# Optimization experiments

Hardware: AMD Instinct MI355X
Metric: run time of the kernel (lower is better)

## Reference

```python
import jax, jax.numpy as jnp
from jax import lax

D_MODEL = 1024
BATCH = 32
SEQ = 256
DEPTH = 2
DEC_BATCH = 2
DEC_SEQ = 2048
PAST_LEN = 512

GRID_W = 64
HEAD_DIM = 64
GROUP_WIDTH = D_MODEL // 4
CONV_CH = GROUP_WIDTH
MLA_HEADS = GROUP_WIDTH // HEAD_DIM
MLA_NOPE = 64
MLA_ROPE = 32
MLA_V = GROUP_WIDTH // MLA_HEADS
MLA_Q_LORA = 192
MLA_KV_LORA = 128
GQA_HEADS = GROUP_WIDTH // HEAD_DIM
GQA_KV_HEADS = 2
SWA_HEADS = GROUP_WIDTH // HEAD_DIM
SWA_KV_HEADS = 2
WINDOW = 128
Q_BLOCK = 128
D_FF = 2816
ROPE_THETA = 10000.0
EPS = 1e-6
NEG_INF = -1e30
ATTN_SCALE = HEAD_DIM ** -0.5
MLA_SCALE = (MLA_NOPE + MLA_ROPE) ** -0.5
IN_SIZES = (3 * CONV_CH, MLA_Q_LORA, MLA_KV_LORA, MLA_ROPE, GQA_HEADS * HEAD_DIM,
            2 * GQA_KV_HEADS * HEAD_DIM, SWA_HEADS * HEAD_DIM, 2 * SWA_KV_HEADS * HEAD_DIM)
IN_COLS = sum(IN_SIZES)
IN_SPLITS = tuple(sum(IN_SIZES[:i + 1]) for i in range(len(IN_SIZES) - 1))


def rmsnorm(x, g):
    xf = x.astype(jnp.float32)
    y = xf * lax.rsqrt(jnp.mean(xf * xf, axis=-1, keepdims=True) + EPS)
    return (y * g.astype(jnp.float32)).astype(x.dtype)


def conv3(x, w):
    xp = jnp.pad(x, ((0, 0), (1, 1), (0, 0)))
    return xp[:, :-2] * w[0] + xp[:, 1:-1] * w[1] + xp[:, 2:] * w[2]


def axial_tables(T, dim):
    rows = T // GRID_W
    row = jnp.repeat(jnp.arange(rows, dtype=jnp.float32), GRID_W)
    col = jnp.tile(jnp.arange(GRID_W, dtype=jnp.float32), rows)
    half = dim // 2
    inv = jnp.power(ROPE_THETA, -jnp.arange(0, half, 2, dtype=jnp.float32) / half)
    ar = row[:, None] * inv
    ac = col[:, None] * inv
    return (jnp.cos(ar)[:, None, :], jnp.sin(ar)[:, None, :], jnp.cos(ac)[:, None, :], jnp.sin(ac)[:, None, :])


def rope_half(x, c, s):
    x1, x2 = jnp.split(x, 2, axis=-1)
    return jnp.concatenate([x1 * c - x2 * s, x2 * c + x1 * s], axis=-1)


def axial_rope(x, tables):
    cr, sr, cc, sc = tables
    xr, xc = jnp.split(x.astype(jnp.float32), 2, axis=-1)
    return jnp.concatenate([rope_half(xr, cr, sr), rope_half(xc, cc, sc)], axis=-1).astype(x.dtype)


def group_heads(q, kvh):
    B, T, H, d = q.shape
    return q.reshape(B, T, kvh, H // kvh, d)


def blocked_attention(qs, ks, vs, scale, sink=None):
    B, T, KVH, G, _ = qs[0].shape
    nb = T // Q_BLOCK
    qb = tuple(jnp.moveaxis(q.reshape(B, nb, Q_BLOCK, *q.shape[2:]), 1, 0) for q in qs)
    sizes = [k.shape[1] for k in ks]

    def one(qblk):
        logits = [jnp.einsum('bqkgd,bskd->bkgqs', qi, ki).astype(jnp.float32) * scale for qi, ki in zip(qblk, ks)]
        if sink is not None:
            logits.append(jnp.broadcast_to(sink.reshape(KVH, G)[None, :, :, None, None].astype(jnp.float32),
                                           (B, KVH, G, Q_BLOCK, 1)))
        p = jax.nn.softmax(jnp.concatenate(logits, axis=-1), axis=-1)
        outs = []
        off = 0
        for vi, n in zip(vs, sizes):
            outs.append(jnp.einsum('bkgqs,bskd->bqkgd', p[..., off:off + n].astype(vi.dtype), vi))
            off += n
        return sum(outs[1:], outs[0])

    o = lax.map(one, qb)
    return jnp.moveaxis(o, 0, 1).reshape(B, T, -1)


def windowed_attention(q, k, v, q_ctx, k_ctx, v_ctx, sink, scale):
    B, T, KVH, G, Dh = q.shape
    nb = T // Q_BLOCK
    W3 = 3 * Q_BLOCK

    def band(a):
        ab = jnp.pad(a, ((0, 0), (Q_BLOCK, Q_BLOCK), (0, 0), (0, 0))).reshape(B, nb + 2, Q_BLOCK, KVH, a.shape[-1])
        return jnp.concatenate([ab[:, :-2], ab[:, 1:-1], ab[:, 2:]], axis=2)

    kw, vw = band(k), band(v)
    qb = q.reshape(B, nb, Q_BLOCK, KVH, G, Dh)
    qcb = q_ctx.reshape(B, nb, Q_BLOCK, KVH, G, Dh)
    qpos = jnp.arange(nb)[:, None, None] * Q_BLOCK + jnp.arange(Q_BLOCK)[None, :, None]
    kpos = jnp.arange(nb)[:, None, None] * Q_BLOCK - Q_BLOCK + jnp.arange(W3)[None, None, :]
    valid = (jnp.abs(kpos - qpos) <= WINDOW) & (kpos >= 0) & (kpos < T)
    s_loc = jnp.einsum('bnqkgd,bnskd->bnkgqs', qb, kw).astype(jnp.float32) * scale
    s_loc = jnp.where(valid[None, :, None, None], s_loc, NEG_INF)
    s_ctx = jnp.einsum('bnqkgd,bskd->bnkgqs', qcb, k_ctx).astype(jnp.float32) * scale
    s_sink = jnp.broadcast_to(sink.reshape(KVH, G)[None, None, :, :, None, None].astype(jnp.float32),
                              (B, nb, KVH, G, Q_BLOCK, 1))
    p = jax.nn.softmax(jnp.concatenate([s_loc, s_ctx, s_sink], axis=-1), axis=-1)
    L = k_ctx.shape[1]
    out = (jnp.einsum('bnkgqs,bnskd->bnqkgd', p[..., :W3].astype(vw.dtype), vw)
           + jnp.einsum('bnkgqs,bskd->bnqkgd', p[..., W3:W3 + L].astype(v_ctx.dtype), v_ctx))
    return out.reshape(B, T, KVH * G * Dh)


def mla_kv(ckv, kpe, w_kv_b):
    B, S, _ = ckv.shape
    kv = (ckv @ w_kv_b).reshape(B, S, MLA_HEADS, MLA_NOPE + MLA_V)
    k_nope, v = jnp.split(kv, [MLA_NOPE], axis=-1)
    k = jnp.concatenate([k_nope, jnp.broadcast_to(kpe, (B, S, MLA_HEADS, MLA_ROPE)).astype(k_nope.dtype)], axis=-1)
    return k, v


def layer(x, cond, lp, cache=None, ropes=None):
    B, T, _ = x.shape
    mod = (jax.nn.silu(cond) @ lp['w_ada'] + lp['b_ada'])[:, None, :]
    sh1, sc1, g1, sh2, sc2, g2 = jnp.split(mod, 6, axis=-1)
    h = rmsnorm(x, lp['norm1']) * (1 + sc1) + sh1
    proj = h @ lp['w_in']
    pa, pcq, pckv, pkpe, pq_c, pkv_c, pq_d, pkv_d = jnp.split(proj, IN_SPLITS, axis=-1)
    xa, gb, gc = jnp.split(pa, 3, axis=-1)
    y_a = gb * conv3(gc * xa, lp['conv_a'])
    cq = rmsnorm(pcq, lp['mla_q_norm'])
    q = (cq @ lp['mla_wq_b']).reshape(B, T, MLA_HEADS, MLA_NOPE + MLA_ROPE)
    q_nope, q_pe = jnp.split(q, [MLA_NOPE], axis=-1)
    ckv = rmsnorm(pckv, lp['mla_kv_norm'])
    kpe = pkpe[:, :, None, :]
    qc = rmsnorm(pq_c.reshape(B, T, GQA_HEADS, HEAD_DIM), lp['gqa_q_norm'])
    kc, vc = jnp.split(pkv_c.reshape(B, T, 2 * GQA_KV_HEADS, HEAD_DIM), 2, axis=2)
    kc = rmsnorm(kc, lp['gqa_k_norm'])
    qd = pq_d.reshape(B, T, SWA_HEADS, HEAD_DIM)
    kd, vd = jnp.split(pkv_d.reshape(B, T, 2 * SWA_KV_HEADS, HEAD_DIM), 2, axis=2)
    q_mla_raw = jnp.concatenate([q_nope, q_pe], axis=-1)[:, :, :, None, :]
    if cache is None:
        k_m, v_m = mla_kv(ckv, kpe, lp['mla_wkv_b'])
        y_b = blocked_attention((q_mla_raw,), (k_m,), (v_m,), MLA_SCALE)
        y_c = blocked_attention((group_heads(qc, GQA_KV_HEADS),), (kc,), (vc,), ATTN_SCALE)
        y_d = blocked_attention((group_heads(qd, SWA_KV_HEADS),), (kd,), (vd,), ATTN_SCALE, lp['swa_sink'])
        new = (ckv, pkpe, kc, vc, kd, vd)
    else:
        ckv_x, kpe_x, kc_x, vc_x, kd_x, vd_x = cache
        rope64, rope32 = ropes
        q_mla_rot = jnp.concatenate([q_nope, axial_rope(q_pe, rope32)], axis=-1)[:, :, :, None, :]
        k_l, v_l = mla_kv(ckv, axial_rope(kpe, rope32), lp['mla_wkv_b'])
        k_x, v_x = mla_kv(ckv_x, kpe_x[:, :, None, :], lp['mla_wkv_b'])
        y_b = blocked_attention((q_mla_rot, q_mla_raw), (k_l, k_x), (v_l, v_x), MLA_SCALE)
        y_c = blocked_attention((group_heads(axial_rope(qc, rope64), GQA_KV_HEADS), group_heads(qc, GQA_KV_HEADS)),
                                (axial_rope(kc, rope64), kc_x), (vc, vc_x), ATTN_SCALE)
        y_d = windowed_attention(group_heads(axial_rope(qd, rope64), SWA_KV_HEADS), axial_rope(kd, rope64), vd,
                                 group_heads(qd, SWA_KV_HEADS), kd_x, vd_x, lp['swa_sink'], ATTN_SCALE)
        new = None
    y = jnp.concatenate([y_a, y_b, y_c, y_d], axis=-1) @ lp['w_out']
    x = x + g1 * y
    h = rmsnorm(x, lp['norm2']) * (1 + sc2) + sh2
    u = conv3(h @ lp['w_up'], lp['conv_ff'])
    ua, ub = jnp.split(u, 2, axis=-1)
    x = x + g2 * ((jax.nn.silu(ua) * ub) @ lp['w_down'])
    return x, new


def setup_inputs(seed: int = 0) -> dict:
    key = jax.random.key(seed)
    ks = iter(jax.random.split(key, 32))
    nrm = lambda shape, s: jax.random.normal(next(ks), shape, jnp.float32) * s
    gain = lambda shape: 1.0 + nrm(shape, 0.05)
    L = DEPTH
    return {
        'x_prompt': nrm((BATCH, SEQ, D_MODEL), 1.0),
        'x_sample': nrm((DEC_BATCH, DEC_SEQ, D_MODEL), 1.0),
        'cache_mla_ckv': nrm((DEC_BATCH, L, PAST_LEN, MLA_KV_LORA), 1.0),
        'cache_mla_kpe': nrm((DEC_BATCH, L, PAST_LEN, MLA_ROPE), 1.0),
        'cache_gqa_k': nrm((DEC_BATCH, L, PAST_LEN, GQA_KV_HEADS, HEAD_DIM), 1.0),
        'cache_gqa_v': nrm((DEC_BATCH, L, PAST_LEN, GQA_KV_HEADS, HEAD_DIM), 1.0),
        'cache_swa_k': nrm((DEC_BATCH, L, PAST_LEN, SWA_KV_HEADS, HEAD_DIM), 1.0),
        'cache_swa_v': nrm((DEC_BATCH, L, PAST_LEN, SWA_KV_HEADS, HEAD_DIM), 1.0),
        'c': nrm((DEC_BATCH, D_MODEL), 1.0),
        'c_ctx': nrm((D_MODEL,), 1.0),
        'w_ada': nrm((L, D_MODEL, 6 * D_MODEL), D_MODEL ** -0.5),
        'b_ada': nrm((L, 6 * D_MODEL), 0.01),
        'norm1': gain((L, D_MODEL)),
        'w_in': nrm((L, D_MODEL, IN_COLS), D_MODEL ** -0.5),
        'conv_a': nrm((L, 3, CONV_CH), 0.5),
        'mla_q_norm': gain((L, MLA_Q_LORA)),
        'mla_wq_b': nrm((L, MLA_Q_LORA, MLA_HEADS * (MLA_NOPE + MLA_ROPE)), MLA_Q_LORA ** -0.5),
        'mla_kv_norm': gain((L, MLA_KV_LORA)),
        'mla_wkv_b': nrm((L, MLA_KV_LORA, MLA_HEADS * (MLA_NOPE + MLA_V)), MLA_KV_LORA ** -0.5),
        'gqa_q_norm': gain((L, HEAD_DIM)),
        'gqa_k_norm': gain((L, HEAD_DIM)),
        'swa_sink': nrm((L, SWA_HEADS), 0.5),
        'w_out': nrm((L, D_MODEL, D_MODEL), D_MODEL ** -0.5),
        'norm2': gain((L, D_MODEL)),
        'w_up': nrm((L, D_MODEL, 2 * D_FF), D_MODEL ** -0.5),
        'conv_ff': nrm((L, 3, 2 * D_FF), 0.5),
        'w_down': nrm((L, D_FF, D_MODEL), D_FF ** -0.5),
        'final_norm': gain((D_MODEL,)),
    }


def reference(x_prompt, x_sample, cache_mla_ckv, cache_mla_kpe, cache_gqa_k, cache_gqa_v, cache_swa_k, cache_swa_v,
              c, c_ctx, w_ada, b_ada, norm1, w_in, conv_a, mla_q_norm, mla_wq_b, mla_kv_norm, mla_wkv_b,
              gqa_q_norm, gqa_k_norm, swa_sink, w_out, norm2, w_up, conv_ff, w_down, final_norm):
    T_lat = x_sample.shape[1]
    ropes = (axial_tables(T_lat, HEAD_DIM), axial_tables(T_lat, MLA_ROPE))
    xp, xs = x_prompt, x_sample
    states = []
    for l in range(DEPTH):
# ... rest of the reference not shown
```

## Files before the change

### kernel.hip

```cpp
#include <hip/hip_runtime.h>
#include <hip/hip_cooperative_groups.h>
#include <cstdio>
#include <cstdint>
namespace cg = cooperative_groups;

namespace pg8 {
#define PG8_LAS __attribute__((address_space(3)))
typedef unsigned short bf16_t;
typedef short bf16x8 __attribute__((ext_vector_type(8)));
typedef float f32x4 __attribute__((ext_vector_type(4)));
typedef unsigned u32x4 __attribute__((ext_vector_type(4)));
constexpr int BM = 256, BK = 64, HALF = 128, HTB = HALF * BK * 2, STAGE_BYTES = 8 * HTB, NXCD = 8, WGM = 8;

__host__ __device__ __forceinline__ int lds_byte(int r, int c) { const int st = (r >> 4) * 2 + (c >> 5), rr = r & 15, cc = c & 31, ob = rr * 64 + cc * 2; return st * 1024 + (ob ^ (((ob >> 9) & 1) << 5)); }
__host__ __device__ __forceinline__ void stage_rc(int b, int& R, int& C) { const int st = b / 1024, sb = b % 1024, swz = sb ^ (((sb >> 9) & 1) << 5); R = (st >> 1) * 16 + swz / 64; C = (st & 1) * 32 + (swz % 64) / 2; }
__host__ __device__ __forceinline__ int perm32(int rho) { const int n = rho >> 4, i = rho & 15; return 8 * (i >> 2) + 4 * n + (i & 3); }

struct Unit { int pm, pn; };
struct Gemm { const bf16_t* A; const bf16_t* Bt; int M, N, K; };

struct StaticOrder {
    int nM, nN, nwg, G, c;
    __host__ __device__ void init(int M, int N, int G_, int c_) { nM = M / BM; nN = N / BM; nwg = nM * nN; G = G_; c = c_; }
    __host__ __device__ bool next(int i, Unit& u) const {
        const long L = (long)i * G + c; if (L >= nwg) return false;
        int wgid = (int)L; { const int q = nwg / NXCD, r = nwg % NXCD, xcd = wgid % NXCD, off = wgid / NXCD; wgid = (xcd < r ? xcd * (q + 1) : r * (q + 1) + (xcd - r) * q) + off; }
        const int nig = WGM * nN, gid = wgid / nig, fm = gid * WGM, gsz = (nM - fm) < WGM ? (nM - fm) : WGM;
        u.pm = fm + ((wgid % nig) % gsz); u.pn = (wgid % nig) / gsz; return true;
    }
    __device__ __forceinline__ void a_ready(const Unit&) const {}
    __device__ __forceinline__ void done(const Unit&) const {}
};

__device__ __forceinline__ unsigned cvt_pk_bf16(float lo, float hi) { unsigned r; asm volatile("v_cvt_pk_bf16_f32 %0, %1, %2" : "=v"(r) : "v"(lo), "v"(hi)); return r; }

struct EpiBf16 {
    static constexpr bool PERM = true, AFTER_DRAIN = false;
    bf16_t* O; int ldc;
    __device__ __forceinline__ void operator()(const f32x4 (&acc)[2][2][4][2], const Unit& u, int wr, int wc, int fr, int fq) const {
        const int row0 = u.pm * BM + wr * 64 + fr; const int col0 = u.pn * BM + wc * 32 + 8 * fq;
#pragma unroll
        for (int ai = 0; ai < 2; ++ai)
#pragma unroll
            for (int m = 0; m < 4; ++m) { bf16_t* rowp = O + (size_t)(row0 + ai * HALF + m * 16) * ldc + col0;
#pragma unroll
                for (int bj = 0; bj < 2; ++bj) { const f32x4 v0 = acc[ai][bj][m][0], v1 = acc[ai][bj][m][1];
                    u32x4 w; w.x = cvt_pk_bf16(v0[0], v0[1]); w.y = cvt_pk_bf16(v0[2], v0[3]); w.z = cvt_pk_bf16(v1[0], v1[1]); w.w = cvt_pk_bf16(v1[2], v1[3]);
                    *(u32x4*)(rowp + bj * HALF) = w; } }
    }
};
struct EpiResid {
    static constexpr bool PERM = false, AFTER_DRAIN = false;
    const float* r0; const float* r1; float* out; const float* gate;
    __device__ __forceinline__ void operator()(const f32x4 (&acc)[2][2][4][2], const Unit& u, int wr, int wc, int fr, int fq) const {
        const int cnd = u.pm < 32 ? 0 : 1 + ((u.pm - 32) >> 3);
        const float* gp = gate + cnd * 6144;
        const int col0 = u.pn * BM + wc * 32 + 4 * fq;
        const int rowb = u.pm * BM + wr * 64 + fr;
        const float* rs = (u.pm < 32 ? r0 + (size_t)rowb * 1024 : r1 + (size_t)(rowb - 8192) * 1024) + col0;
        float* op = out + (size_t)rowb * 1024 + col0;
        f32x4 gv[2][2];
#pragma unroll
        for (int bj = 0; bj < 2; ++bj)
#pragma unroll
            for (int n = 0; n < 2; ++n) gv[bj][n] = *(const f32x4*)(gp + col0 + bj * HALF + n * 16);
        f32x4 xc[2][2], xn[2][2];
#pragma unroll
        for (int bj = 0; bj < 2; ++bj)
#pragma unroll
            for (int n = 0; n < 2; ++n) xc[bj][n] = *(const f32x4*)(rs + bj * HALF + n * 16);
#pragma unroll
        for (int it = 0; it < 8; ++it) { const int ai = it >> 2, m = it & 3; const size_t ro = (size_t)(ai * HALF + m * 16) * 1024;
            if (it < 7) { const int ai2 = (it + 1) >> 2, m2 = (it + 1) & 3; const size_t ro2 = (size_t)(ai2 * HALF + m2 * 16) * 1024;
#pragma unroll
                for (int bj = 0; bj < 2; ++bj)
#pragma unroll
                    for (int n = 0; n < 2; ++n) xn[bj][n] = *(const f32x4*)(rs + ro2 + bj * HALF + n * 16); }
#pragma unroll
            for (int bj = 0; bj < 2; ++bj)
#pragma unroll
                for (int n = 0; n < 2; ++n) *(f32x4*)(op + ro + bj * HALF + n * 16) = xc[bj][n] + gv[bj][n] * acc[ai][bj][m][n];
#pragma unroll
            for (int bj = 0; bj < 2; ++bj)
#pragma unroll
                for (int n = 0; n < 2; ++n) xc[bj][n] = xn[bj][n];
        }
    }
};

template <class Epi, class Sched, bool ALIGN_EPI = false, bool SP2 = false>
__device__ __forceinline__ void gemm_phase(PG8_LAS unsigned char* lds, const Gemm g, const Sched& S, const Epi& E, const int tid) {
    const int wid = __builtin_amdgcn_readfirstlane(tid >> 6), lane = tid & 63, wr = wid >> 2, wc = wid & 3, fr = lane & 15, fq = lane >> 4;
    const int K = g.K, nt = K / BK;
    unsigned voffA[2], voffB[2];
#pragma unroll
    for (int i = 0; i < 2; ++i) { int R, C; stage_rc(tid * 16 + i * 8192, R, C); const int Rb = Epi::PERM ? ((R & ~31) + perm32(R & 31)) : R;
// ... 98 lines not shown
    PG8_BAR;
#undef PG8_SA
#undef PG8_SB
#undef PG8_STAGE
#undef PG8_LDA
#undef PG8_LDB
#undef PG8_MMA
#undef PG8_WAIT_V
#undef PG8_WAIT_L
#undef PG8_BAR
#undef PG8_SCHED
}
}

#define LAS __attribute__((address_space(3)))
typedef unsigned short bf16;
typedef float f32x4 __attribute__((ext_vector_type(4)));
typedef short bf16x8 __attribute__((ext_vector_type(8)));
typedef unsigned u32x4 __attribute__((ext_vector_type(4)));
typedef unsigned u32x2 __attribute__((ext_vector_type(2)));

constexpr int NW = 8, NT = 512;
constexpr int DM = 1024, NTOK = 12288, NPR = 8192, NKR = 13312, INC = 2144, INP = 2304, DFF = 2816, DUP = 5632;
constexpr float EPS = 1e-6f, LOG2E = 1.4426950408889634f;
constexpr float QS = 0.125f * LOG2E;
constexpr float MLAQS = 0.10206207261596575f * LOG2E;

constexpr size_t MiB = 1u << 20;
constexpr size_t WS_CTL = 0, WS_MOD = 1 * MiB, WS_ROPE = 1 * MiB + 256 * 1024, WS_W = 2 * MiB, W_LSTRIDE = 24 * MiB;
constexpr size_t W_IN = 0, W_OUT = 4718592, W_UP = W_OUT + 2097152, W_DOWN = W_UP + 11534336, W_B2 = W_DOWN + 5767168;
static_assert(W_B2 + 786432 <= W_LSTRIDE, "weights");
constexpr size_t WS_XN = 50 * MiB, WS_PROJ = 74 * MiB, WS_A2 = 128 * MiB, WS_MQKV = 138 * MiB, WS_QC = 164 * MiB, WS_KPE = 203 * MiB, WS_YCAT = 204 * MiB;
constexpr size_t WS_ACT = 50 * MiB, WS_U = 116 * MiB, WS_END = 248 * MiB;
constexpr size_t QSZ = (size_t)NKR * 256 * 2, KSZ = (size_t)NKR * 128 * 2;
constexpr int LDS_BYTES = 131072 + 4096, LDS_CTL = 131072;
constexpr size_t WS_BAR = 16384;

struct Args { const float* in[28]; float* out; unsigned char* ws; };

__device__ __forceinline__ unsigned f2bf(float f) { unsigned u = __builtin_bit_cast(unsigned, f); return (u + 0x7fffu + ((u >> 16) & 1u)) >> 16; }
__device__ __forceinline__ unsigned pk2(float lo, float hi) { unsigned r; asm("v_cvt_pk_bf16_f32 %0, %1, %2" : "=v"(r) : "v"(lo), "v"(hi)); return r; }
__device__ __forceinline__ float bflo(unsigned u) { return __builtin_bit_cast(float, u << 16); }
__device__ __forceinline__ float bfhi(unsigned u) { return __builtin_bit_cast(float, u & 0xffff0000u); }
__device__ __forceinline__ f32x4 ld4bf(const bf16* p) { const u32x2 u = *(const u32x2*)p; return (f32x4){bflo(u.x), bfhi(u.x), bflo(u.y), bfhi(u.y)}; }
__device__ __forceinline__ void st4bf(bf16* p, f32x4 v) { u32x2 u; u.x = pk2(v[0], v[1]); u.y = pk2(v[2], v[3]); *(u32x2*)p = u; }
__device__ __forceinline__ float shx(float v, int m, int lane) { return __builtin_bit_cast(float, __builtin_amdgcn_ds_bpermute((lane ^ m) << 2, __builtin_bit_cast(int, v))); }
__device__ __forceinline__ float wave_sum(float v, int lane) {
#pragma unroll
    for (int o = 1; o < 64; o <<= 1) v += shx(v, o, lane);
    return v;
}
__device__ __forceinline__ float sum16(float v, int lane) {
#pragma unroll
    for (int o = 1; o < 16; o <<= 1) v += shx(v, o, lane);
    return v;
}
__device__ __forceinline__ float dot4(f32x4 a) { return (a[0] * a[0] + a[1] * a[1]) + (a[2] * a[2] + a[3] * a[3]); }
__device__ __forceinline__ f32x4 shfl4(f32x4 v, int m, int lane) { return (f32x4){shx(v[0], m, lane), shx(v[1], m, lane), shx(v[2], m, lane), shx(v[3], m, lane)}; }

__device__ __forceinline__ void transpose_item(const float* W, int N, bf16* WT, int ldk, int row_off, int k_off, float scale, LAS float* scr, int item, int lane) {
    const int nblk = N / 32, kb = item / nblk, nb = item % nblk, k0 = 64 * kb, n0 = 32 * nb;
#pragma unroll 8
    for (int i = 0; i < 32; ++i) { const int kk = 2 * i + (lane >> 5); scr[kk * 33 + (lane & 31)] = W[(size_t)(k0 + kk) * N + n0 + (lane & 31)] * scale; }
    asm volatile("s_waitcnt lgkmcnt(0)" ::: "memory");
    const int c = lane & 7;
#pragma unroll
    for (int j = 0; j < 4; ++j) { const int n = (lane >> 3) + 8 * j; const LAS float* s = scr + (8 * c) * 33 + n;
        u32x4 o; o.x = pk2(s[0 * 33], s[1 * 33]); o.y = pk2(s[2 * 33], s[3 * 33]); o.z = pk2(s[4 * 33], s[5 * 33]); o.w = pk2(s[6 * 33], s[7 * 33]);
        *(u32x4*)(WT + (size_t)(row_off + n0 + n) * ldk + k_off + k0 + 8 * c) = o; }
    asm volatile("s_waitcnt lgkmcnt(0)" ::: "memory");
}

__device__ __forceinline__ void phase0(const Args& a, LAS unsigned char* lds, int tid, int lane, int wave) {
    unsigned char* ws = a.ws;
    const int G = gridDim.x, bid = blockIdx.x;
    if (bid < 96) {
        LAS float* sl = (LAS float*)(lds + 16384);
        for (int e = tid; e < 3072; e += NT) { const int c = e >> 10, k = e & 1023; const float v = c == 0 ? a.in[9][k] : a.in[8][(c - 1) * 1024 + k]; sl[e] = v / (1.f + __expf(-v)); }
        __syncthreads();
    }
    for (int it = bid; it < 96; it += G) {
        const int l = it / 48, n0 = (it % 48) * 128;
        const float* wa = a.in[10] + (size_t)l * 1024 * 6144;
        const LAS float* sl = (const LAS float*)(lds + 16384);
        float acc[3][2] = {{0.f, 0.f}, {0.f, 0.f}, {0.f, 0.f}};
        const int kb = wave * 128;
#pragma unroll 16
        for (int k = 0; k < 128; ++k) {
// ... 18 lines not shown
            rt[e] = __cosf(ang); rt[1024 + e] = __sinf(ang); }
        for (int e = tid; e < 512; e += NT) { const int pos = e >> 3, i = e & 7; const float inv = exp2f(-(float)(2 * i) / 16.f * 13.287712379549449f); const float ang = (float)pos * inv;
            rt[2048 + e] = __cosf(ang); rt[2560 + e] = __sinf(ang); }
    }
    const int gt = bid * NT + tid, NGT = G * NT;
    if (gt < 256) ((unsigned*)(ws + WS_CTL))[gt] = 0u;
    if (gt < 3456) ((unsigned*)(ws + WS_BAR))[gt] = 0u;
    for (int l = 0; l < 2; ++l) {
        bf16* b2 = (bf16*)(ws + WS_W + l * W_LSTRIDE + W_B2);
        for (int ch = gt; ch < 1024 * 48; ch += NGT) { const int n = ch / 48, k = (ch % 48) * 8;
            const bool data = (n < 384 && k < 192) || (n >= 384 && n < 896 && k >= 192 && k < 320);
            if (!data) *(u32x4*)(b2 + (size_t)n * 384 + k) = (u32x4){0u, 0u, 0u, 0u}; }
        bf16* wi = (bf16*)(ws + WS_W + l * W_LSTRIDE + W_IN) + (size_t)INC * 1024;
        for (int ch = gt; ch < 160 * 128; ch += NGT) *(u32x4*)(wi + (size_t)ch * 8) = (u32x4){0u, 0u, 0u, 0u};
    }
    LAS float* scr = (LAS float*)(lds + 32768 + wave * 12288);
    const int gw = bid * NW + wave, NGW = G * NW;
    constexpr int I_IN = 16 * 67, I_OUT = 16 * 32, I_UP = 16 * 176, I_DN = 44 * 32, I_Q = 3 * 12, I_KV = 2 * 16, I_L = I_IN + I_OUT + I_UP + I_DN + I_Q + I_KV;
    for (int it = gw; it < 2 * I_L; it += NGW) {
        const int l = it / I_L; int r = it % I_L;
        unsigned char* wl = ws + WS_W + l * W_LSTRIDE;
        if (r < I_IN) { transpose_item(a.in[13] + (size_t)l * 1024 * INC, INC, (bf16*)(wl + W_IN), 1024, 0, 0, 1.f, scr, r, lane); continue; } r -= I_IN;
        if (r < I_OUT) { transpose_item(a.in[22] + (size_t)l * 1024 * 1024, 1024, (bf16*)(wl + W_OUT), 1024, 0, 0, 1.f, scr, r, lane); continue; } r -= I_OUT;
        if (r < I_UP) { transpose_item(a.in[24] + (size_t)l * 1024 * DUP, DUP, (bf16*)(wl + W_UP), 1024, 0, 0, 1.f, scr, r, lane); continue; } r -= I_UP;
        if (r < I_DN) { transpose_item(a.in[26] + (size_t)l * DFF * 1024, 1024, (bf16*)(wl + W_DOWN), DFF, 0, 0, 1.f, scr, r, lane); continue; } r -= I_DN;
        if (r < I_Q) { transpose_item(a.in[16] + (size_t)l * 192 * 384, 384, (bf16*)(wl + W_B2), 384, 0, 0, MLAQS, scr, r, lane); continue; } r -= I_Q;
        transpose_item(a.in[18] + (size_t)l * 128 * 512, 512, (bf16*)(wl + W_B2), 384, 384, 192, 1.f, scr, r, lane);
    }
}

__device__ __forceinline__ void norm_mod_phase(const float* x0, const float* x1, const float* nw, const float* mod, int sc_off, int sh_off, bf16* XN, int lane, int gw, int NGW) {
    for (int row = gw; row < NTOK; row += NGW) {
        const float* xr = row < NPR ? x0 + (size_t)row * DM : x1 + (size_t)(row - NPR) * DM;
        const int c = row < NPR ? 0 : 1 + ((row - NPR) >> 11);
        const float* mp = mod + c * 6144;
        f32x4 v[4]; float ss = 0.f;
#pragma unroll
        for (int j = 0; j < 4; ++j) { v[j] = *(const f32x4*)(xr + 4 * (lane + 64 * j)); ss += dot4(v[j]); }
        const float rs = rsqrtf(wave_sum(ss, lane) * (1.f / DM) + EPS);
#pragma unroll
        for (int j = 0; j < 4; ++j) { const int col = 4 * (lane + 64 * j);
            const f32x4 g = *(const f32x4*)(nw + col), sc = *(const f32x4*)(mp + sc_off + col), sh = *(const f32x4*)(mp + sh_off + col);
            const f32x4 h = v[j] * rs * g * (1.f + sc) + sh;
            st4bf(XN + (size_t)row * DM + col, h); }
    }
}

struct P3Ptrs {
    const bf16* PROJ; bf16 *A2, *KPE, *YCAT, *Qc_rot, *Qc_raw, *Kc, *Vc, *Qd_rot, *Qd_raw, *Kd, *Vd;
    const float *conv_a, *gq_mla, *gkv_mla, *gq, *gk, *rope;
    const float *c_ckv, *c_kpe, *c_gk, *c_gv, *c_sk, *c_sv;
    float *o_ckv, *o_kpe, *o_gk, *o_gv, *o_sk, *o_sv;
    int l;
};
__device__ __forceinline__ f32x4 rope64(f32x4 v, int jl, int prow, int pcol, const float* rt, int lane) {
    const f32x4 pr = shfl4(v, 4, lane);
    const int pos = jl < 8 ? prow : pcol, fi = 4 * (jl & 3);
    const f32x4 c = *(const f32x4*)(rt + pos * 16 + fi), s = *(const f32x4*)(rt + 1024 + pos * 16 + fi);
    const float sg = (jl & 4) ? 1.f : -1.f;
// ... 335 lines not shown

#ifndef PH
#define PH 0xFFFF
#endif
#define ON(k) ((PH >> (k)) & 1)
#ifndef REP
#define REP 0
#endif
#define NREP(k) (1 + ((REP >> (k)) & 1))
__global__ void __launch_bounds__(NT, 2) mega_fwd(Args a_unused) {
    extern __shared__ __attribute__((aligned(16))) unsigned char lds[];
    cg::grid_group grid = cg::this_grid();
    const int G = gridDim.x, bid = blockIdx.x;
    const int wave_s = __builtin_amdgcn_readfirstlane(threadIdx.x >> 6);
    PG8_LAS unsigned char* ring = (PG8_LAS unsigned char*)lds;
#define PHASE_BEGIN int tid = wave_s * 64 + lane_id_volatile(); asm volatile("" : "+v"(tid)); const Args* ap_ = (const Args*)__builtin_amdgcn_kernarg_segment_ptr(); asm volatile("" : "+s"(ap_)); const Args& a = *ap_; unsigned char* ws = a.ws; float* out = a.out; \
    const int lane = tid & 63, wave = __builtin_amdgcn_readfirstlane(tid >> 6); const int gw = bid * NW + wave, NGW = G * NW, gt = bid * NT + tid, NGT = G * NT; \
    (void)lane; (void)wave; (void)gw; (void)NGW; (void)gt; (void)NGT; (void)out; \
    const float* mod = (const float*)(ws + WS_MOD); const float* rope = (const float*)(ws + WS_ROPE); (void)mod; (void)rope; \
    bf16* XN = (bf16*)(ws + WS_XN); bf16* PROJ = (bf16*)(ws + WS_PROJ); bf16* A2 = (bf16*)(ws + WS_A2); bf16* MQKV = (bf16*)(ws + WS_MQKV); \
    bf16* KPE = (bf16*)(ws + WS_KPE); bf16* YCAT = (bf16*)(ws + WS_YCAT); bf16* ACT = (bf16*)(ws + WS_ACT); bf16* U = (bf16*)(ws + WS_U); \
    bf16* Qc_rot = (bf16*)(ws + WS_QC); bf16* Qc_raw = (bf16*)(ws + WS_QC + QSZ); bf16* Kc = (bf16*)(ws + WS_QC + 2 * QSZ); bf16* Vc = (bf16*)(ws + WS_QC + 2 * QSZ + KSZ); \
    bf16* Qd_rot = (bf16*)(ws + WS_QC + 2 * QSZ + 2 * KSZ); bf16* Qd_raw = Qd_rot + (size_t)NKR * 256; bf16* Kd = Qd_raw + (size_t)NKR * 256; bf16* Vd = Kd + (size_t)NKR * 128; \
    (void)XN; (void)PROJ; (void)A2; (void)MQKV; (void)KPE; (void)YCAT; (void)ACT; (void)U; (void)Qc_rot; (void)Qc_raw; (void)Kc; (void)Vc; (void)Qd_rot; (void)Qd_raw; (void)Kd; (void)Vd;
#define GSYNC() do { const Args* bp_ = (const Args*)__builtin_amdgcn_kernarg_segment_ptr(); asm volatile("" : "+s"(bp_)); XcdBarrier xb_; xb_.bar = (unsigned*)(bp_->ws + WS_BAR); xb_.x = xb_xcc_id(); \
    xb_.st = (volatile LAS unsigned*)((LAS unsigned char*)lds + LDS_CTL + 32); xcd_barrier(xb_, wave_s * 64 + lane_id_volatile()); } while (0)
#define LAYER_VALS const float* modl = mod + (size_t)l * 3 * 6144; unsigned char* wl = ws + WS_W + l * W_LSTRIDE; (void)modl; (void)wl; \
    const float* x0 = l == 0 ? a.in[0] : out; const float* x1 = l == 0 ? a.in[1] : out + (size_t)NPR * DM; (void)x0; (void)x1;

    if (threadIdx.x < 16) ((volatile LAS unsigned*)((LAS unsigned char*)lds + LDS_CTL))[threadIdx.x] = 0u;
    __syncthreads();
    for (int rep = 0; rep < NREP(0); ++rep) {
    if (ON(0)) { PHASE_BEGIN phase0(a, (LAS unsigned char*)lds, tid, lane, wave); }
    if (rep == 0) { grid.sync(); { PHASE_BEGIN if (tid == 0) (void)xb_add((unsigned*)(ws + WS_BAR) + XB_XCNT(xb_xcc_id()), 1u); } } else GSYNC(); }

#pragma unroll
    for (int l = 0; l < 2; ++l) {
        for (int rep = 0; rep < NREP(1); ++rep) {
        if (ON(1)) { PHASE_BEGIN LAYER_VALS norm_mod_phase(x0, x1, a.in[12] + l * DM, modl, 1024, 0, XN, lane, gw, NGW); }
        GSYNC(); }
        for (int rep = 0; rep < NREP(2); ++rep) {
        if (ON(2)) { PHASE_BEGIN LAYER_VALS pg8::Gemm g{XN, (const bf16*)(wl + W_IN), NTOK, INP, DM}; pg8::StaticOrder S; S.init(NTOK, INP, G, bid); pg8::EpiBf16 E{PROJ, INP};
          pg8::gemm_phase<pg8::EpiBf16, pg8::StaticOrder, true, true>(ring, g, S, E, tid); }
        GSYNC(); }
        for (int rep = 0; rep < NREP(3); ++rep) {
        if (ON(3)) { PHASE_BEGIN P3Ptrs P; P.PROJ = PROJ; P.A2 = A2; P.KPE = KPE; P.YCAT = YCAT; P.Qc_rot = Qc_rot; P.Qc_raw = Qc_raw; P.Kc = Kc; P.Vc = Vc; P.Qd_rot = Qd_rot; P.Qd_raw = Qd_raw; P.Kd = Kd; P.Vd = Vd;
          P.conv_a = a.in[14]; P.gq_mla = a.in[15]; P.gkv_mla = a.in[17]; P.gq = a.in[19]; P.gk = a.in[20]; P.rope = rope;
          P.c_ckv = a.in[2]; P.c_kpe = a.in[3]; P.c_gk = a.in[4]; P.c_gv = a.in[5]; P.c_sk = a.in[6]; P.c_sv = a.in[7];
          P.o_ckv = out + 12582912; P.o_kpe = out + 14680064; P.o_gk = out + 15204352; P.o_gv = out + 17301504; P.o_sk = out + 19398656; P.o_sv = out + 21495808; P.l = l;
          p3_phase(P, lane, gw, NGW); }
        GSYNC(); }
        for (int rep = 0; rep < NREP(4); ++rep) {
        if (ON(4)) { PHASE_BEGIN LAYER_VALS pg8::Gemm g{A2, (const bf16*)(wl + W_B2), NKR, 1024, 384}; pg8::StaticOrder S; S.init(NKR, 1024, G, bid); pg8::EpiBf16 E{MQKV, 1024};
          pg8::gemm_phase<pg8::EpiBf16, pg8::StaticOrder, true, true>(ring, g, S, E, tid); }
        GSYNC(); }
        for (int rep = 0; rep < NREP(5); ++rep) {
        if (ON(5)) { PHASE_BEGIN AttnBufs B; B.MQKV = MQKV; B.KPE = KPE; B.Qc_rot = Qc_rot; B.Qc_raw = Qc_raw; B.Kc = Kc; B.Vc = Vc; B.Qd_rot = Qd_rot; B.Qd_raw = Qd_raw; B.Kd = Kd; B.Vd = Vd; B.YCAT = YCAT;
          B.sink = a.in[21] + l * 4; B.rope = rope; B.ctr = (unsigned*)(ws + WS_CTL) + 64 * l + 128 * rep;
          attn_phase(B, (LAS unsigned char*)lds, tid, lane, wave); }
        GSYNC(); }
        for (int rep = 0; rep < (l == 0 ? NREP(11) : 1); ++rep) {
        if (ON(6)) { PHASE_BEGIN LAYER_VALS pg8::Gemm g{YCAT, (const bf16*)(wl + W_OUT), NTOK, DM, DM}; pg8::StaticOrder S; S.init(NTOK, DM, G, bid); pg8::EpiResid E{x0, x1, out, modl + 2048};
          pg8::gemm_phase<pg8::EpiResid, pg8::StaticOrder, true, true>(ring, g, S, E, tid); }
        GSYNC(); }
        for (int rep = 0; rep < NREP(7); ++rep) {
        if (ON(7)) { PHASE_BEGIN LAYER_VALS norm_mod_phase(out, out + (size_t)NPR * DM, a.in[23] + l * DM, modl, 4096, 3072, XN, lane, gw, NGW); }
        GSYNC(); }
        for (int rep = 0; rep < NREP(8); ++rep) {
        if (ON(8)) { PHASE_BEGIN LAYER_VALS pg8::Gemm g{XN, (const bf16*)(wl + W_UP), NTOK, DUP, DM}; pg8::StaticOrder S; S.init(NTOK, DUP, G, bid); pg8::EpiBf16 E{U, DUP};
          pg8::gemm_phase<pg8::EpiBf16, pg8::StaticOrder, true, true>(ring, g, S, E, tid); }
        GSYNC(); }
        for (int rep = 0; rep < NREP(9); ++rep) {
        if (ON(9)) { PHASE_BEGIN convgate_phase(U, a.in[25] + (size_t)l * 3 * DUP, ACT, gt, NGT); }
        GSYNC(); }
        for (int rep = 0; rep < NREP(12); ++rep) {
        if (ON(10)) { PHASE_BEGIN LAYER_VALS pg8::Gemm g{ACT, (const bf16*)(wl + W_DOWN), NTOK, DM, DFF}; pg8::StaticOrder S; S.init(NTOK, DM, G, bid); pg8::EpiResid E{out, out + (size_t)NPR * DM, (rep + 1 < NREP(12)) ? (float*)(ws + WS_U) : out, modl + 5120};
          pg8::gemm_phase<pg8::EpiResid, pg8::StaticOrder, true, true>(ring, g, S, E, tid); }
        GSYNC(); }
    }
#ifdef XSYNC
    for (int i = 0; i < XSYNC; ++i) GSYNC();
#endif
    { PHASE_BEGIN
    for (int row = gw; row < NTOK; row += NGW) {
        float* xr = out + (size_t)row * DM;
        f32x4 v[4]; float ss = 0.f;
#pragma unroll
        for (int j = 0; j < 4; ++j) { v[j] = *(const f32x4*)(xr + 4 * (lane + 64 * j)); ss += dot4(v[j]); }
        const float rs = rsqrtf(wave_sum(ss, lane) * (1.f / DM) + EPS);
#pragma unroll
        for (int j = 0; j < 4; ++j) { const int col = 4 * (lane + 64 * j); *(f32x4*)(xr + col) = v[j] * rs * *(const f32x4*)(a.in[27] + col); }
    } }
}
// ... 22 lines not shown
```

Before: 1.351 ms.

## Fuse adaLN RMSNorm into residual GEMM epilogues with precomputed shift biases

```diff
diff --git a/kernel.hip b/kernel.hip
--- a/kernel.hip
+++ b/kernel.hip
@@ -38,6 +38,7 @@
     static constexpr bool PERM = true, AFTER_DRAIN = false;
     bf16_t* O; int ldc;
     __device__ __forceinline__ void operator()(const f32x4 (&acc)[2][2][4][2], const Unit& u, int wr, int wc, int fr, int fq) const {
+        asm volatile("" : "+v"(fr), "+v"(fq));
         const int row0 = u.pm * BM + wr * 64 + fr; const int col0 = u.pn * BM + wc * 32 + 8 * fq;
 #pragma unroll
         for (int ai = 0; ai < 2; ++ai)
@@ -45,6 +46,34 @@
             for (int m = 0; m < 4; ++m) { bf16_t* rowp = O + (size_t)(row0 + ai * HALF + m * 16) * ldc + col0;
 #pragma unroll
                 for (int bj = 0; bj < 2; ++bj) { const f32x4 v0 = acc[ai][bj][m][0], v1 = acc[ai][bj][m][1];
+                    u32x4 w; w.x = cvt_pk_bf16(v0[0], v0[1]); w.y = cvt_pk_bf16(v0[2], v0[3]); w.z = cvt_pk_bf16(v1[0], v1[1]); w.w = cvt_pk_bf16(v1[2], v1[3]);
+                    *(u32x4*)(rowp + bj * HALF) = w; } }
+    }
+};
+__device__ __forceinline__ float shx_(float v, int m, int lane) { return __builtin_bit_cast(float, __builtin_amdgcn_ds_bpermute((lane ^ m) << 2, __builtin_bit_cast(int, v))); }
+struct EpiBf16RS {
+    static constexpr bool PERM = true, AFTER_DRAIN = false;
+    bf16_t* O; int ldc; const float* SS; const float* bias; int ldb;
+    __device__ __forceinline__ void operator()(const f32x4 (&acc)[2][2][4][2], const Unit& u, int wr, int wc, int fr, int fq) const {
+        asm volatile("" : "+v"(fr), "+v"(fq));
+        const int cnd = u.pm < 32 ? 0 : 1 + ((u.pm - 32) >> 3);
+        const int row0 = u.pm * BM + wr * 64 + fr; const int col0 = u.pn * BM + wc * 32 + 8 * fq;
+        const float* bp = bias + (size_t)cnd * ldb + col0;
+        f32x4 bv[2][2];
+#pragma unroll
+        for (int bj = 0; bj < 2; ++bj)
+#pragma unroll
+            for (int n = 0; n < 2; ++n) bv[bj][n] = *(const f32x4*)(bp + bj * HALF + 4 * n);
+#pragma unroll
+        for (int ai = 0; ai < 2; ++ai)
+#pragma unroll
+            for (int m = 0; m < 4; ++m) { const int row = row0 + ai * HALF + m * 16; const float* sp = SS + (size_t)row * 16;
+                const f32x4 s0 = *(const f32x4*)sp, s1 = *(const f32x4*)(sp + 4), s2 = *(const f32x4*)(sp + 8), s3 = *(const f32x4*)(sp + 12);
+                const f32x4 st = (s0 + s1) + (s2 + s3);
+                const float rs = __builtin_amdgcn_rsqf(((st[0] + st[1]) + (st[2] + st[3])) * (1.f / 1024.f) + 1e-6f);
+                bf16_t* rowp = O + (size_t)row * ldc + col0;
+#pragma unroll
+                for (int bj = 0; bj < 2; ++bj) { const f32x4 v0 = acc[ai][bj][m][0] * rs + bv[bj][0], v1 = acc[ai][bj][m][1] * rs + bv[bj][1];
                     u32x4 w; w.x = cvt_pk_bf16(v0[0], v0[1]); w.y = cvt_pk_bf16(v0[2], v0[3]); w.z = cvt_pk_bf16(v1[0], v1[1]); w.w = cvt_pk_bf16(v1[2], v1[3]);
                     *(u32x4*)(rowp + bj * HALF) = w; } }
     }
@@ -52,18 +81,23 @@
 struct EpiResid {
     static constexpr bool PERM = false, AFTER_DRAIN = false;
     const float* r0; const float* r1; float* out; const float* gate;
+    bf16_t* XN; float* SS; const float* nrm; const float* sc;
     __device__ __forceinline__ void operator()(const f32x4 (&acc)[2][2][4][2], const Unit& u, int wr, int wc, int fr, int fq) const {
+        asm volatile("" : "+v"(fr), "+v"(fq));
         const int cnd = u.pm < 32 ? 0 : 1 + ((u.pm - 32) >> 3);
         const float* gp = gate + cnd * 6144;
         const int col0 = u.pn * BM + wc * 32 + 4 * fq;
         const int rowb = u.pm * BM + wr * 64 + fr;
         const float* rs = (u.pm < 32 ? r0 + (size_t)rowb * 1024 : r1 + (size_t)(rowb - 8192) * 1024) + col0;
         float* op = out + (size_t)rowb * 1024 + col0;
-        f32x4 gv[2][2];
+        const bool prep = XN != nullptr;
+        f32x4 gv[2][2], hv[2][2];
 #pragma unroll
         for (int bj = 0; bj < 2; ++bj)
 #pragma unroll
-            for (int n = 0; n < 2; ++n) gv[bj][n] = *(const f32x4*)(gp + col0 + bj * HALF + n * 16);
+            for (int n = 0; n < 2; ++n) { gv[bj][n] = *(const f32x4*)(gp + col0 + bj * HALF + n * 16);
+                hv[bj][n] = (f32x4){0.f, 0.f, 0.f, 0.f};
+                if (prep) hv[bj][n] = *(const f32x4*)(nrm + col0 + bj * HALF + n * 16) * (1.f + *(const f32x4*)(sc + cnd * 6144 + col0 + bj * HALF + n * 16)); }
         f32x4 xc[2][2], xn[2][2];
 #pragma unroll
         for (int bj = 0; bj < 2; ++bj)
@@ -76,10 +110,18 @@
                 for (int bj = 0; bj < 2; ++bj)
 #pragma unroll
                     for (int n = 0; n < 2; ++n) xn[bj][n] = *(const f32x4*)(rs + ro2 + bj * HALF + n * 16); }
+            float ssq = 0.f;
 #pragma unroll
             for (int bj = 0; bj < 2; ++bj)
 #pragma unroll
-                for (int n = 0; n < 2; ++n) *(f32x4*)(op + ro + bj * HALF + n * 16) = xc[bj][n] + gv[bj][n] * acc[ai][bj][m][n];
+                for (int n = 0; n < 2; ++n) { const f32x4 v = xc[bj][n] + gv[bj][n] * acc[ai][bj][m][n];
+                    *(f32x4*)(op + ro + bj * HALF + n * 16) = v;
+                    if (prep) { ssq += (v[0] * v[0] + v[1] * v[1]) + (v[2] * v[2] + v[3] * v[3]); const f32x4 h = v * hv[bj][n];
+                        unsigned w0 = cvt_pk_bf16(h[0], h[1]), w1 = cvt_pk_bf16(h[2], h[3]);
+                        typedef unsigned u32x2_ __attribute__((ext_vector_type(2)));
+                        *(u32x2_*)(XN + (size_t)(rowb + ai * HALF + m * 16) * 1024 + col0 + bj * HALF + n * 16) = (u32x2_){w0, w1}; } }
+            if (prep) { const int lane = fq * 16 + fr; ssq += shx_(ssq, 16, lane); ssq += shx_(ssq, 32, lane);
+                if (fq == 0) SS[(size_t)(rowb + ai * HALF + m * 16) * 16 + u.pn * 4 + wc] = ssq; }
 #pragma unroll
             for (int bj = 0; bj < 2; ++bj)
 #pragma unroll
@@ -208,6 +250,7 @@
 }
 
 #define LAS __attribute__((address_space(3)))
+#define CAS __attribute__((address_space(4)))
 typedef unsigned short bf16;
 typedef float f32x4 __attribute__((ext_vector_type(4)));
 typedef short bf16x8 __attribute__((ext_vector_type(8)));
@@ -225,9 +268,11 @@
 constexpr size_t W_IN = 0, W_OUT = 4718592, W_UP = W_OUT + 2097152, W_DOWN = W_UP + 11534336, W_B2 = W_DOWN + 5767168;
 static_assert(W_B2 + 786432 <= W_LSTRIDE, "weights");
 constexpr size_t WS_XN = 50 * MiB, WS_PROJ = 74 * MiB, WS_A2 = 128 * MiB, WS_MQKV = 138 * MiB, WS_QC = 164 * MiB, WS_KPE = 203 * MiB, WS_YCAT = 204 * MiB;
-constexpr size_t WS_ACT = 50 * MiB, WS_U = 116 * MiB, WS_END = 248 * MiB;
+constexpr size_t WS_ACT = 50 * MiB, WS_U = 116 * MiB, WS_SS1 = 248 * MiB, WS_SS2 = 249 * MiB, WS_END = 250 * MiB;
+constexpr size_t WS_BIAS = 65536;
+constexpr int NBIAS = 2304 + 5632;
 constexpr size_t QSZ = (size_t)NKR * 256 * 2, KSZ = (size_t)NKR * 128 * 2;
-constexpr int LDS_BYTES = 131072 + 4096, LDS_CTL = 131072;
+constexpr int LDS_BYTES = 163840, LDS_CTL = 163840 - 256;
 constexpr size_t WS_BAR = 16384;
 
 struct Args { const float* in[28]; float* out; unsigned char* ws; };
@@ -253,19 +298,22 @@
 __device__ __forceinline__ f32x4 shfl4(f32x4 v, int m, int lane) { return (f32x4){shx(v[0], m, lane), shx(v[1], m, lane), shx(v[2], m, lane), shx(v[3], m, lane)}; }
 
 __device__ __forceinline__ void transpose_item(const float* W, int N, bf16* WT, int ldk, int row_off, int k_off, float scale, LAS float* scr, int item, int lane) {
-    const int nblk = N / 32, kb = item / nblk, nb = item % nblk, k0 = 64 * kb, n0 = 32 * nb;
-#pragma unroll 8
-    for (int i = 0; i < 32; ++i) { const int kk = 2 * i + (lane >> 5); scr[kk * 33 + (lane & 31)] = W[(size_t)(k0 + kk) * N + n0 + (lane & 31)] * scale; }
+    const int nblk = (N + 63) / 64, kb = item / nblk, nb = item % nblk, k0 = 64 * kb, n0 = 64 * nb;
+    const bool act = n0 + lane < N;
+    const float* wp = W + (size_t)k0 * N + n0 + lane;
+#pragma unroll 16
+    for (int i = 0; i < 64; ++i) { const float v = act ? wp[(size_t)i * N] : 0.f; scr[i * 65 + lane] = v * scale; }
     asm volatile("s_waitcnt lgkmcnt(0)" ::: "memory");
     const int c = lane & 7;
 #pragma unroll
-    for (int j = 0; j < 4; ++j) { const int n = (lane >> 3) + 8 * j; const LAS float* s = scr + (8 * c) * 33 + n;
-        u32x4 o; o.x = pk2(s[0 * 33], s[1 * 33]); o.y = pk2(s[2 * 33], s[3 * 33]); o.z = pk2(s[4 * 33], s[5 * 33]); o.w = pk2(s[6 * 33], s[7 * 33]);
-        *(u32x4*)(WT + (size_t)(row_off + n0 + n) * ldk + k_off + k0 + 8 * c) = o; }
+    for (int j = 0; j < 8; ++j) { const int n = (lane >> 3) + 8 * j; const LAS float* s = scr + (8 * c) * 65 + n;
+        u32x4 o; o.x = pk2(s[0 * 65], s[1 * 65]); o.y = pk2(s[2 * 65], s[3 * 65]); o.z = pk2(s[4 * 65], s[5 * 65]); o.w = pk2(s[6 * 65], s[7 * 65]);
+        if (n0 + n < N) *(u32x4*)(WT + (size_t)(row_off + n0 + n) * ldk + k_off + k0 + 8 * c) = o; }
     asm volatile("s_waitcnt lgkmcnt(0)" ::: "memory");
 }
 
-__device__ __forceinline__ void phase0(const Args& a, LAS unsigned char* lds, int tid, int lane, int wave) {
+template <class ArgsRef>
+__device__ __forceinline__ void phase0(const ArgsRef& a, LAS unsigned char* lds, int tid, int lane, int wave) {
     unsigned char* ws = a.ws;
     const int G = gridDim.x, bid = blockIdx.x;
     if (bid < 96) {
@@ -314,9 +362,9 @@
         bf16* wi = (bf16*)(ws + WS_W + l * W_LSTRIDE + W_IN) + (size_t)INC * 1024;
         for (int ch = gt; ch < 160 * 128; ch += NGT) *(u32x4*)(wi + (size_t)ch * 8) = (u32x4){0u, 0u, 0u, 0u};
     }
-    LAS float* scr = (LAS float*)(lds + 32768 + wave * 12288);
+    LAS float* scr = (LAS float*)(lds + 28672 + wave * 16640);
     const int gw = bid * NW + wave, NGW = G * NW;
-    constexpr int I_IN = 16 * 67, I_OUT = 16 * 32, I_UP = 16 * 176, I_DN = 44 * 32, I_Q = 3 * 12, I_KV = 2 * 16, I_L = I_IN + I_OUT + I_UP + I_DN + I_Q + I_KV;
+    constexpr int I_IN = 16 * 34, I_OUT = 16 * 16, I_UP = 16 * 88, I_DN = 44 * 16, I_Q = 3 * 6, I_KV = 2 * 8, I_L = I_IN + I_OUT + I_UP + I_DN + I_Q + I_KV;
     for (int it = gw; it < 2 * I_L; it += NGW) {
         const int l = it / I_L; int r = it % I_L;
         unsigned char* wl = ws + WS_W + l * W_LSTRIDE;
@@ -329,7 +377,7 @@
     }
 }
 
-__device__ __forceinline__ void norm_mod_phase(const float* x0, const float* x1, const float* nw, const float* mod, int sc_off, int sh_off, bf16* XN, int lane, int gw, int NGW) {
+__device__ __forceinline__ void prep_phase(const float* x0, const float* x1, const float* nw, const float* mod, int sc_off, bf16* XN, float* SS, int lane, int gw, int NGW) {
     for (int row = gw; row < NTOK; row += NGW) {
         const float* xr = row < NPR ? x0 + (size_t)row * DM : x1 + (size_t)(row - NPR) * DM;
         const int c = row < NPR ? 0 : 1 + ((row - NPR) >> 11);
@@ -337,12 +385,50 @@
         f32x4 v[4]; float ss = 0.f;
 #pragma unroll
         for (int j = 0; j < 4; ++j) { v[j] = *(const f32x4*)(xr + 4 * (lane + 64 * j)); ss += dot4(v[j]); }
-        const float rs = rsqrtf(wave_sum(ss, lane) * (1.f / DM) + EPS);
+        ss = wave_sum(ss, lane);
 #pragma unroll
         for (int j = 0; j < 4; ++j) { const int col = 4 * (lane + 64 * j);
-            const f32x4 g = *(const f32x4*)(nw + col), sc = *(const f32x4*)(mp + sc_off + col), sh = *(const f32x4*)(mp + sh_off + col);
-            const f32x4 h = v[j] * rs * g * (1.f + sc) + sh;
-            st4bf(XN + (size_t)row * DM + col, h); }
+            const f32x4 g = *(const f32x4*)(nw + col), sc = *(const f32x4*)(mp + sc_off + col);
+            st4bf(XN + (size_t)row * DM + col, v[j] * g * (1.f + sc)); }
+        if (lane < 16) SS[(size_t)row * 16 + lane] = lane == 0 ? ss : 0.f;
+    }
+}
+__device__ __forceinline__ void bias_phase(unsigned char* ws, int lane, int gw, int NGW) {
+    const float* mod = (const float*)(ws + WS_MOD);
+    float* BIAS = (float*)(ws + WS_BIAS);
+    constexpr int TPL = NBIAS / 4;
+    for (int task = gw; task < 2 * TPL; task += NGW) {
+        const int l = task / TPL, n0 = (task % TPL) * 4;
+        const bool up = n0 >= 2304;
+        const bf16* wt = (const bf16*)(ws + WS_W + l * W_LSTRIDE + (up ? W_UP : W_IN)) + (size_t)(up ? n0 - 2304 : n0) * 1024 + lane * 16;
+        const float* shp = mod + (size_t)l * 3 * 6144 + (up ? 3072 : 0) + lane * 16;
+        float wv[4][16];
+#pragma unroll
+        for (int r = 0; r < 4; ++r) { const u32x4 a = *(const u32x4*)(wt + (size_t)r * 1024), b = *(const u32x4*)(wt + (size_t)r * 1024 + 8);
+            wv[r][0] = bflo(a.x); wv[r][1] = bfhi(a.x); wv[r][2] = bflo(a.y); wv[r][3] = bfhi(a.y); wv[r][4] = bflo(a.z); wv[r][5] = bfhi(a.z); wv[r][6] = bflo(a.w); wv[r][7] = bfhi(a.w);
+            wv[r][8] = bflo(b.x); wv[r][9] = bfhi(b.x); wv[r][10] = bflo(b.y); wv[r][11] = bfhi(b.y); wv[r][12] = bflo(b.z); wv[r][13] = bfhi(b.z); wv[r][14] = bflo(b.w); wv[r][15] = bfhi(b.w); }
+        float acc[3][4];
+#pragma unroll
+        for (int c = 0; c < 3; ++c) {
+            float sh[16];
+#pragma unroll
+            for (int q = 0; q < 4; ++q) { const f32x4 t = *(const f32x4*)(shp + c * 6144 + 4 * q); sh[4 * q] = t[0]; sh[4 * q + 1] = t[1]; sh[4 * q + 2] = t[2]; sh[4 * q + 3] = t[3]; }
+#pragma unroll
+            for (int r = 0; r < 4; ++r) { float a = 0.f;
+#pragma unroll
+                for (int e = 0; e < 16; ++e) a += sh[e] * wv[r][e];
+                acc[c][r] = a; }
+        }
+#pragma unroll
+        for (int o = 1; o < 64; o <<= 1)
+#pragma unroll
+            for (int c = 0; c < 3; ++c)
+#pragma unroll
+                for (int r = 0; r < 4; ++r) acc[c][r] += shx(acc[c][r], o, lane);
+        if (lane == 0) {
+#pragma unroll
+            for (int c = 0; c < 3; ++c) *(f32x4*)(BIAS + (size_t)(l * 3 + c) * NBIAS + n0) = (f32x4){acc[c][0], acc[c][1], acc[c][2], acc[c][3]};
+        }
     }
 }
 
@@ -708,7 +794,7 @@
     const int G = gridDim.x, bid = blockIdx.x;
     const int wave_s = __builtin_amdgcn_readfirstlane(threadIdx.x >> 6);
     PG8_LAS unsigned char* ring = (PG8_LAS unsigned char*)lds;
-#define PHASE_BEGIN int tid = wave_s * 64 + lane_id_volatile(); asm volatile("" : "+v"(tid)); const Args* ap_ = (const Args*)__builtin_amdgcn_kernarg_segment_ptr(); asm volatile("" : "+s"(ap_)); const Args& a = *ap_; unsigned char* ws = a.ws; float* out = a.out; \
+#define PHASE_BEGIN int tid = wave_s * 64 + lane_id_volatile(); asm volatile("" : "+v"(tid)); const CAS Args* ap_ = (const CAS Args*)__builtin_amdgcn_kernarg_segment_ptr(); asm volatile("" : "+s"(ap_)); const CAS Args& a = *ap_; unsigned char* ws = a.ws; float* out = a.out; \
     const int lane = tid & 63, wave = __builtin_amdgcn_readfirstlane(tid >> 6); const int gw = bid * NW + wave, NGW = G * NW, gt = bid * NT + tid, NGT = G * NT; \
     (void)lane; (void)wave; (void)gw; (void)NGW; (void)gt; (void)NGT; (void)out; \
     const float* mod = (const float*)(ws + WS_MOD); const float* rope = (const float*)(ws + WS_ROPE); (void)mod; (void)rope; \
@@ -717,7 +803,7 @@
     bf16* Qc_rot = (bf16*)(ws + WS_QC); bf16* Qc_raw = (bf16*)(ws + WS_QC + QSZ); bf16* Kc = (bf16*)(ws + WS_QC + 2 * QSZ); bf16* Vc = (bf16*)(ws + WS_QC + 2 * QSZ + KSZ); \
     bf16* Qd_rot = (bf16*)(ws + WS_QC + 2 * QSZ + 2 * KSZ); bf16* Qd_raw = Qd_rot + (size_t)NKR * 256; bf16* Kd = Qd_raw + (size_t)NKR * 256; bf16* Vd = Kd + (size_t)NKR * 128; \
     (void)XN; (void)PROJ; (void)A2; (void)MQKV; (void)KPE; (void)YCAT; (void)ACT; (void)U; (void)Qc_rot; (void)Qc_raw; (void)Kc; (void)Vc; (void)Qd_rot; (void)Qd_raw; (void)Kd; (void)Vd;
-#define GSYNC() do { const Args* bp_ = (const Args*)__builtin_amdgcn_kernarg_segment_ptr(); asm volatile("" : "+s"(bp_)); XcdBarrier xb_; xb_.bar = (unsigned*)(bp_->ws + WS_BAR); xb_.x = xb_xcc_id(); \
+#define GSYNC() do { const CAS Args* bp_ = (const CAS Args*)__builtin_amdgcn_kernarg_segment_ptr(); asm volatile("" : "+s"(bp_)); XcdBarrier xb_; xb_.bar = (unsigned*)(bp_->ws + WS_BAR); xb_.x = xb_xcc_id(); \
     xb_.st = (volatile LAS unsigned*)((LAS unsigned char*)lds + LDS_CTL + 32); xcd_barrier(xb_, wave_s * 64 + lane_id_volatile()); } while (0)
 #define LAYER_VALS const float* modl = mod + (size_t)l * 3 * 6144; unsigned char* wl = ws + WS_W + l * W_LSTRIDE; (void)modl; (void)wl; \
     const float* x0 = l == 0 ? a.in[0] : out; const float* x1 = l == 0 ? a.in[1] : out + (size_t)NPR * DM; (void)x0; (void)x1;
@@ -728,14 +814,15 @@
     if (ON(0)) { PHASE_BEGIN phase0(a, (LAS unsigned char*)lds, tid, lane, wave); }
     if (rep == 0) { grid.sync(); { PHASE_BEGIN if (tid == 0) (void)xb_add((unsigned*)(ws + WS_BAR) + XB_XCNT(xb_xcc_id()), 1u); } } else GSYNC(); }
 
+    if (ON(1)) { PHASE_BEGIN bias_phase(ws, lane, gw, NGW);
+        prep_phase(a.in[0], a.in[1], a.in[12], mod, 1024, XN, (float*)(ws + WS_SS1), lane, gw, NGW); }
+    GSYNC();
 #pragma unroll
     for (int l = 0; l < 2; ++l) {
-        for (int rep = 0; rep < NREP(1); ++rep) {
-        if (ON(1)) { PHASE_BEGIN LAYER_VALS norm_mod_phase(x0, x1, a.in[12] + l * DM, modl, 1024, 0, XN, lane, gw, NGW); }
-        GSYNC(); }
         for (int rep = 0; rep < NREP(2); ++rep) {
-        if (ON(2)) { PHASE_BEGIN LAYER_VALS pg8::Gemm g{XN, (const bf16*)(wl + W_IN), NTOK, INP, DM}; pg8::StaticOrder S; S.init(NTOK, INP, G, bid); pg8::EpiBf16 E{PROJ, INP};
-          pg8::gemm_phase<pg8::EpiBf16, pg8::StaticOrder, true, true>(ring, g, S, E, tid); }
+        if (ON(2)) { PHASE_BEGIN LAYER_VALS pg8::Gemm g{XN, (const bf16*)(wl + W_IN), NTOK, INP, DM}; pg8::StaticOrder S; S.init(NTOK, INP, G, bid);
+          pg8::EpiBf16RS E{PROJ, INP, (const float*)(ws + WS_SS1), (const float*)(ws + WS_BIAS) + (size_t)l * 3 * NBIAS, NBIAS};
+          pg8::gemm_phase<pg8::EpiBf16RS, pg8::StaticOrder, true, true>(ring, g, S, E, tid); }
         GSYNC(); }
         for (int rep = 0; rep < NREP(3); ++rep) {
         if (ON(3)) { PHASE_BEGIN P3Ptrs P; P.PROJ = PROJ; P.A2 = A2; P.KPE = KPE; P.YCAT = YCAT; P.Qc_rot = Qc_rot; P.Qc_raw = Qc_raw; P.Kc = Kc; P.Vc = Vc; P.Qd_rot = Qd_rot; P.Qd_raw = Qd_raw; P.Kd = Kd; P.Vd = Vd;
@@ -753,24 +840,22 @@
           B.sink = a.in[21] + l * 4; B.rope = rope; B.ctr = (unsigned*)(ws + WS_CTL) + 64 * l + 128 * rep;
           attn_phase(B, (LAS unsigned char*)lds, tid, lane, wave); }
         GSYNC(); }
-        for (int rep = 0; rep < (l == 0 ? NREP(11) : 1); ++rep) {
-        if (ON(6)) { PHASE_BEGIN LAYER_VALS pg8::Gemm g{YCAT, (const bf16*)(wl + W_OUT), NTOK, DM, DM}; pg8::StaticOrder S; S.init(NTOK, DM, G, bid); pg8::EpiResid E{x0, x1, out, modl + 2048};
+        if (ON(6)) { PHASE_BEGIN LAYER_VALS pg8::Gemm g{YCAT, (const bf16*)(wl + W_OUT), NTOK, DM, DM}; pg8::StaticOrder S; S.init(NTOK, DM, G, bid);
+          pg8::EpiResid E{x0, x1, out, modl + 2048, XN, (float*)(ws + WS_SS2), a.in[23] + l * DM, modl + 4096};
           pg8::gemm_phase<pg8::EpiResid, pg8::StaticOrder, true, true>(ring, g, S, E, tid); }
-        GSYNC(); }
-        for (int rep = 0; rep < NREP(7); ++rep) {
-        if (ON(7)) { PHASE_BEGIN LAYER_VALS norm_mod_phase(out, out + (size_t)NPR * DM, a.in[23] + l * DM, modl, 4096, 3072, XN, lane, gw, NGW); }
-        GSYNC(); }
+        GSYNC();
         for (int rep = 0; rep < NREP(8); ++rep) {
-        if (ON(8)) { PHASE_BEGIN LAYER_VALS pg8::Gemm g{XN, (const bf16*)(wl + W_UP), NTOK, DUP, DM}; pg8::StaticOrder S; S.init(NTOK, DUP, G, bid); pg8::EpiBf16 E{U, DUP};
-          pg8::gemm_phase<pg8::EpiBf16, pg8::StaticOrder, true, true>(ring, g, S, E, tid); }
+        if (ON(8)) { PHASE_BEGIN LAYER_VALS pg8::Gemm g{XN, (const bf16*)(wl + W_UP), NTOK, DUP, DM}; pg8::StaticOrder S; S.init(NTOK, DUP, G, bid);
+          pg8::EpiBf16RS E{U, DUP, (const float*)(ws + WS_SS2), (const float*)(ws + WS_BIAS) + (size_t)l * 3 * NBIAS + 2304, NBIAS};
+          pg8::gemm_phase<pg8::EpiBf16RS, pg8::StaticOrder, true, true>(ring, g, S, E, tid); }
         GSYNC(); }
         for (int rep = 0; rep < NREP(9); ++rep) {
         if (ON(9)) { PHASE_BEGIN convgate_phase(U, a.in[25] + (size_t)l * 3 * DUP, ACT, gt, NGT); }
         GSYNC(); }
-        for (int rep = 0; rep < NREP(12); ++rep) {
-        if (ON(10)) { PHASE_BEGIN LAYER_VALS pg8::Gemm g{ACT, (const bf16*)(wl + W_DOWN), NTOK, DM, DFF}; pg8::StaticOrder S; S.init(NTOK, DM, G, bid); pg8::EpiResid E{out, out + (size_t)NPR * DM, (rep + 1 < NREP(12)) ? (float*)(ws + WS_U) : out, modl + 5120};
+        if (ON(10)) { PHASE_BEGIN LAYER_VALS pg8::Gemm g{ACT, (const bf16*)(wl + W_DOWN), NTOK, DM, DFF}; pg8::StaticOrder S; S.init(NTOK, DM, G, bid);
+          pg8::EpiResid E{out, out + (size_t)NPR * DM, out, modl + 5120, l == 0 ? XN : nullptr, (float*)(ws + WS_SS1), a.in[12] + DM, mod + (size_t)3 * 6144 + 1024};
           pg8::gemm_phase<pg8::EpiResid, pg8::StaticOrder, true, true>(ring, g, S, E, tid); }
-        GSYNC(); }
+        GSYNC();
     }
 #ifdef XSYNC
     for (int i = 0; i < XSYNC; ++i) GSYNC();
```

New measurement: 1.318 ms. -2.4%, faster.
